# Kernel optimization log

Hardware: AMD Instinct MI355X
Metric: run time of the kernel (lower is better)

The kernel has to match this reference:

```python
"""Hybrid bidirectional encoder trunk: DEPTH layers, each a parallel-branch token mixer
(grouped-query attention with per-head q/k RMSNorm and 2-D axial rotary positions, plus a
chunked gMLP spatial-gating branch) merged by per-channel sigmoid gates, followed by a gated
MLP with a centred depthwise convolution. The same parameters process two request groups.

Inputs:  x_prompt (BATCH, SEQ, D_MODEL), x_sample (DEC_BATCH, DEC_SEQ, D_MODEL), weights.
Outputs: (y_prompt (BATCH, SEQ, D_MODEL), y_sample (DEC_BATCH, DEC_SEQ, D_MODEL)).
"""
import math
import jax, jax.numpy as jnp
from jax import lax
import numpy as np

D_MODEL = 1024
BATCH = 4
SEQ = 8192
DEPTH = 4
DEC_BATCH = 32
DEC_SEQ = 2048

GRID_W = 64
HEAD_DIM = 64
N_Q_HEADS = 8
N_KV_HEADS = 2
Q_PER_KV = N_Q_HEADS // N_KV_HEADS
Q_WIDTH = N_Q_HEADS * HEAD_DIM
KV_WIDTH = N_KV_HEADS * HEAD_DIM
SG_GROUPS = 8
SG_GROUP_DIM = 64
SG_WIDTH = SG_GROUPS * SG_GROUP_DIM
CHUNK = 128
Q_BLOCK = 128
D_FF = 2048
CONV_W = 3
ROPE_THETA = 10000.0
EPS = 1e-6
IN_WIDTH = Q_WIDTH + 2 * KV_WIDTH + 2 * SG_WIDTH + 2 * D_MODEL


def rmsnorm(x, g):
    xf = x.astype(jnp.float32)
    y = xf * lax.rsqrt(jnp.mean(xf * xf, axis=-1, keepdims=True) + EPS)
    return (y * g.astype(jnp.float32)).astype(x.dtype)


def axial_rope_tables(seq_len, dtype):
    t = jnp.arange(seq_len)
    row = (t // GRID_W).astype(jnp.float32)
    col = (t % GRID_W).astype(jnp.float32)
    half = HEAD_DIM // 2
    freq = ROPE_THETA ** (-jnp.arange(0, half, 2, dtype=jnp.float32) / half)
    ang_r = row[:, None] * freq[None, :]
    ang_c = col[:, None] * freq[None, :]
    return (jnp.cos(ang_r).astype(dtype), jnp.sin(ang_r).astype(dtype),
            jnp.cos(ang_c).astype(dtype), jnp.sin(ang_c).astype(dtype))


def _rot_half(x, cos, sin):
    x1, x2 = jnp.split(x, 2, axis=-1)
    c = cos[:, None, :]
    s = sin[:, None, :]
    return jnp.concatenate([x1 * c - x2 * s, x1 * s + x2 * c], axis=-1)


def apply_axial_rope(x, tabs):
    cr, sr, cc, sc = tabs
    xr, xc = jnp.split(x, 2, axis=-1)
    return jnp.concatenate([_rot_half(xr, cr, sr), _rot_half(xc, cc, sc)], axis=-1)


def gqa_attention(q, k, v):
    b, s, _, d = q.shape
    nb = s // Q_BLOCK
    scale = 1.0 / math.sqrt(HEAD_DIM)
    qb = q.reshape(b, nb, Q_BLOCK, N_KV_HEADS, Q_PER_KV, d).transpose(1, 0, 2, 3, 4, 5)

    def block(qblk):
        sc = jnp.einsum('bqgrd,bkgd->bgrqk', qblk, k).astype(jnp.float32) * scale
        p = jax.nn.softmax(sc, axis=-1).astype(v.dtype)
        return jnp.einsum('bgrqk,bkgd->bqgrd', p, v)

    o = lax.map(block, qb)
    return o.transpose(1, 0, 2, 3, 4, 5).reshape(b, s, Q_WIDTH)


def spatial_gating(u, vs, sg_norm_g, sg_w, sg_b):
    b, s, _ = u.shape
    n = s // CHUNK
    vs = rmsnorm(vs, sg_norm_g).reshape(b, n, CHUNK, SG_GROUPS, SG_GROUP_DIM)
    sp = jnp.einsum('gpq,bnqgc->bnpgc', sg_w, vs) + jnp.swapaxes(sg_b, 0, 1)[:, :, None]
    return (u.reshape(b, n, CHUNK, SG_GROUPS, SG_GROUP_DIM) * sp).reshape(b, s, SG_WIDTH)


def token_mixer(h, tabs, w_in, q_norm_g, k_norm_g, sg_norm_g, sg_w, sg_b,
                w_branch_a, w_branch_b, w_mix_out):
    b, s, _ = h.shape
    z = h @ w_in
    q, k, v, u, vs, ga, gb = jnp.split(z, np.cumsum(
        [Q_WIDTH, KV_WIDTH, KV_WIDTH, SG_WIDTH, SG_WIDTH, D_MODEL]).tolist(), axis=-1)
    q = rmsnorm(q.reshape(b, s, N_Q_HEADS, HEAD_DIM), q_norm_g)
    k = rmsnorm(k.reshape(b, s, N_KV_HEADS, HEAD_DIM), k_norm_g)
    v = v.reshape(b, s, N_KV_HEADS, HEAD_DIM)
    q = apply_axial_rope(q, tabs)
    k = apply_axial_rope(k, tabs)
    ya = gqa_attention(q, k, v) @ w_branch_a
    yb = spatial_gating(jax.nn.gelu(u), jax.nn.gelu(vs), sg_norm_g, sg_w, sg_b) @ w_branch_b
    m = jax.nn.sigmoid(ga) * ya + jax.nn.sigmoid(gb) * yb
    return m @ w_mix_out


def conv_ffn(h, w_up, conv_w, conv_b, w_down):
    a = h @ w_up
    s = a.shape[1]
    ap = jnp.pad(a, ((0, 0), (CONV_W // 2, CONV_W // 2), (0, 0)))
    c = ap[:, 0:s] * conv_w[0] + ap[:, 1:s + 1] * conv_w[1] + ap[:, 2:s + 2] * conv_w[2] + conv_b
    g, val = jnp.split(c, 2, axis=-1)
    return (jax.nn.gelu(g) * val) @ w_down


def trunk(x, attn_norm_g, w_in, q_norm_g, k_norm_g, sg_norm_g, sg_w, sg_b,
          w_branch_a, w_branch_b, w_mix_out, ffn_norm_g, w_up, conv_w, conv_b,
          w_down, final_norm_g):
    tabs = axial_rope_tables(x.shape[1], x.dtype)
    for l in range(DEPTH):
        x = x + token_mixer(rmsnorm(x, attn_norm_g[l]), tabs, w_in[l], q_norm_g[l],
                            k_norm_g[l], sg_norm_g[l], sg_w[l], sg_b[l],
                            w_branch_a[l], w_branch_b[l], w_mix_out[l])
        x = x + conv_ffn(rmsnorm(x, ffn_norm_g[l]), w_up[l], conv_w[l], conv_b[l], w_down[l])
    return rmsnorm(x, final_norm_g)


def setup_inputs(seed: int = 0) -> dict:
    key = jax.random.key(seed)
    ks = jax.random.split(key, 20)
    f32 = jnp.float32

    def nrm(k, shape, fan_in):
        return jax.random.normal(k, shape, f32) * (fan_in ** -0.5)

    def gain(k, shape):
        return 1.0 + 0.02 * jax.random.normal(k, shape, f32)

    return {
        "x_prompt": jax.random.normal(ks[0], (BATCH, SEQ, D_MODEL), f32),
        "x_sample": jax.random.normal(ks[1], (DEC_BATCH, DEC_SEQ, D_MODEL), f32),
        "attn_norm_g": gain(ks[2], (DEPTH, D_MODEL)),
        "w_in": nrm(ks[3], (DEPTH, D_MODEL, IN_WIDTH), D_MODEL),
        "q_norm_g": gain(ks[4], (DEPTH, HEAD_DIM)),
        "k_norm_g": gain(ks[5], (DEPTH, HEAD_DIM)),
        "sg_norm_g": gain(ks[6], (DEPTH, SG_WIDTH)),
        "sg_w": nrm(ks[7], (DEPTH, SG_GROUPS, CHUNK, CHUNK), CHUNK),
        "sg_b": gain(ks[8], (DEPTH, SG_GROUPS, CHUNK)),
        "w_branch_a": nrm(ks[9], (DEPTH, Q_WIDTH, D_MODEL), Q_WIDTH),
        "w_branch_b": nrm(ks[10], (DEPTH, SG_WIDTH, D_MODEL), SG_WIDTH),
        "w_mix_out": nrm(ks[11], (DEPTH, D_MODEL, D_MODEL), D_MODEL),
        "ffn_norm_g": gain(ks[12], (DEPTH, D_MODEL)),
        "w_up": nrm(ks[13], (DEPTH, D_MODEL, 2 * D_FF), D_MODEL),
        "conv_w": nrm(ks[14], (DEPTH, CONV_W, 2 * D_FF), CONV_W),
        "conv_b": 0.02 * jax.random.normal(ks[15], (DEPTH, 2 * D_FF), f32),
        "w_down": nrm(ks[16], (DEPTH, D_FF, D_MODEL), D_FF),
        "final_norm_g": gain(ks[17], (D_MODEL,)),
    }


def reference(x_prompt, x_sample, attn_norm_g, w_in, q_norm_g, k_norm_g, sg_norm_g,
              sg_w, sg_b, w_branch_a, w_branch_b, w_mix_out, ffn_norm_g, w_up, conv_w,
              conv_b, w_down, final_norm_g):
    y_prompt = trunk(x_prompt, attn_norm_g, w_in, q_norm_g, k_norm_g, sg_norm_g, sg_w, sg_b,
                     w_branch_a, w_branch_b, w_mix_out, ffn_norm_g, w_up, conv_w, conv_b,
                     w_down, final_norm_g)
    y_sample = trunk(x_sample, attn_norm_g, w_in, q_norm_g, k_norm_g, sg_norm_g, sg_w, sg_b,
                     w_branch_a, w_branch_b, w_mix_out, ffn_norm_g, w_up, conv_w, conv_b,
                     w_down, final_norm_g)
    return (y_prompt, y_sample)
```

## Files before the change

kernel.hip:

```cpp
#include <hip/hip_runtime.h>
#include <hip/hip_cooperative_groups.h>
#include <hip/hip_bf16.h>
#include <cstdio>
#include <cstdint>
#include <cmath>
namespace cg = cooperative_groups;

constexpr int M_TOK = 98304, NPROMPT = 32768, SEQ_P = 8192, SEQ_S = 2048;
constexpr int DMOD = 1024, INW = 3840, DFF = 2048, NLAYER = 4;
constexpr float EPS = 1e-6f;
constexpr float C2 = 0.125f * 1.4426950408889634f;

#define LAS __attribute__((address_space(3)))
typedef unsigned short bf16_t;
typedef short bf16x8 __attribute__((ext_vector_type(8)));
typedef float f32x4 __attribute__((ext_vector_type(4)));
typedef float f32x2 __attribute__((ext_vector_type(2)));
typedef unsigned u32x4 __attribute__((ext_vector_type(4)));
typedef unsigned u32x2 __attribute__((ext_vector_type(2)));

typedef __bf16 bf16x2_t_ __attribute__((ext_vector_type(2)));
__device__ __forceinline__ unsigned cvt_pk_bf16(float lo, float hi) { f32x2 v = {lo, hi}; bf16x2_t_ b = __builtin_convertvector(v, bf16x2_t_); return __builtin_bit_cast(unsigned, b); }
__device__ __forceinline__ float bf_lo(unsigned w) { return __uint_as_float(w << 16); }
__device__ __forceinline__ float bf_hi(unsigned w) { return __uint_as_float(w & 0xffff0000u); }
// ... 171 lines not shown
#pragma unroll
                            for (int n = 0; n < 2; ++n) { const f32x4 v = acc[ai][bj][m][n]; sq += (v.x * v.x + v.y * v.y) + (v.z * v.z + v.w * v.w); }
                        sq += __shfl_xor(sq, 16); sq += __shfl_xor(sq, 32);
                        const float rn = __builtin_amdgcn_rsqf(sq * (1.0f / 64.0f) + EPS) * osc;
                        const int pcol = (t0 + j) & 63;
                        const f32x4 cc0 = *(const f32x4*)(rope + (pcol * 16 + 4 * fq) * 2), cc1 = *(const f32x4*)(rope + (pcol * 16 + 4 * fq) * 2 + 4);
#pragma unroll
                        for (int bj = 0; bj < 2; ++bj) {
                            const f32x4 t0v = bj == 0 ? rr0 : cc0, t1v = bj == 0 ? rr1 : cc1;
                            const f32x4 x1 = acc[ai][bj][m][0] * gv[bj][0] * rn, x2 = acc[ai][bj][m][1] * gv[bj][1] * rn;
                            const f32x4 cs = (f32x4){t0v.x, t0v.z, t1v.x, t1v.z}, sn = (f32x4){t0v.y, t0v.w, t1v.y, t1v.w};
                            const f32x4 o1 = x1 * cs - x2 * sn, o2 = x1 * sn + x2 * cs;
                            u32x2 w1, w2; w1.x = cvt_pk_bf16(o1.x, o1.y); w1.y = cvt_pk_bf16(o1.z, o1.w); w2.x = cvt_pk_bf16(o2.x, o2.y); w2.y = cvt_pk_bf16(o2.z, o2.w);
                            bf16_t* p = dst + (size_t)j * pitch + 32 * bj + 4 * fq;
                            *(u32x2*)p = w1; *(u32x2*)(p + 16) = w2;
                        }
                    }
            } else {
                bf16_t* dst = Vb + (size_t)t0 * 128 + (wc - 2) * 64;
#pragma unroll
                for (int ai = 0; ai < 2; ++ai)
#pragma unroll
                    for (int m = 0; m < 4; ++m)
#pragma unroll
                        for (int bj = 0; bj < 2; ++bj)
#pragma unroll
                            for (int n = 0; n < 2; ++n) { const f32x4 v = acc[ai][bj][m][n]; u32x2 w; w.x = cvt_pk_bf16(v.x, v.y); w.y = cvt_pk_bf16(v.z, v.w);
                                *(u32x2*)(dst + (size_t)(4 * ai + m) * 128 + 32 * bj + 16 * n + 4 * fq) = w; }
            }
        }
    }
};
struct EpiVS {
    const float* ss; bf16_t* VST; float* ssg;
    __device__ __forceinline__ void operator()(f32x4 (&acc)[2][2][4][2], const Unit& u, int wr, int wc, int fr, int fq) const {
        const int t0 = u.pm * 256 + wr * 128 + fr * 8;
        { float rs[8]; load_rs8(ss, t0, fq, rs, M_TOK - 1);
#pragma unroll
          for (int ai = 0; ai < 2; ++ai)
#pragma unroll
            for (int m = 0; m < 4; ++m)
#pragma unroll
                for (int bj = 0; bj < 2; ++bj)
#pragma unroll
                    for (int n = 0; n < 2; ++n) acc[ai][bj][m][n] = acc[ai][bj][m][n] * rs[4 * ai + m]; }
        const int pn = u.pn;
        {
            const int chunk = 2 * u.pm + wr;
            bf16_t* dst = VST + ((size_t)chunk * 512 + 256 * (pn - 5) + 32 * wc + 8 * fq) * 128 + 8 * fr;
#pragma unroll
            for (int ai = 0; ai < 2; ++ai)
#pragma unroll
                for (int m = 0; m < 4; ++m) {
                    float sq = 0.f;
#pragma unroll
                    for (int bj = 0; bj < 2; ++bj)
#pragma unroll
                        for (int n = 0; n < 2; ++n) { f32x4 v = acc[ai][bj][m][n]; v = (f32x4){gelu_t(v.x), gelu_t(v.y), gelu_t(v.z), gelu_t(v.w)}; acc[ai][bj][m][n] = v;
                            sq += (v.x * v.x + v.y * v.y) + (v.z * v.z + v.w * v.w); }
                    sq += __shfl_xor(sq, 16); sq += __shfl_xor(sq, 32);
                    if (fq == 0) ssg[(size_t)(t0 + 4 * ai + m) * 8 + 4 * (pn - 5) + wc] = sq;
                    asm volatile("" : "+v"(acc[ai][0][m][0]), "+v"(acc[ai][0][m][1]), "+v"(acc[ai][1][m][0]), "+v"(acc[ai][1][m][1]));
                }
#pragma unroll
            for (int bj = 0; bj < 2; ++bj)
#pragma unroll
                for (int n = 0; n < 2; ++n)
#pragma unroll
                    for (int i = 0; i < 4; ++i) {
                        u32x4 w; w.x = cvt_pk_bf16(acc[0][bj][0][n][i], acc[0][bj][1][n][i]); w.y = cvt_pk_bf16(acc[0][bj][2][n][i], acc[0][bj][3][n][i]);
                        w.z = cvt_pk_bf16(acc[1][bj][0][n][i], acc[1][bj][1][n][i]); w.w = cvt_pk_bf16(acc[1][bj][2][n][i], acc[1][bj][3][n][i]);
                        *(u32x4*)(dst + (size_t)(128 * bj + 4 * n + i) * 128) = w;
                    }
        }
    }
};
struct EpiEW {
    const float* ss; bf16_t* QU; bf16_t* GA; bf16_t* GB;
    __device__ __forceinline__ void operator()(f32x4 (&acc)[2][2][4][2], const Unit& u, int wr, int wc, int fr, int fq) const {
        const int t0 = u.pm * 256 + wr * 128 + fr * 8;
        float rs[8]; load_rs8(ss, t0, fq, rs, M_TOK - 1);
        const int pn = u.pn;
        const bool isu = pn < 5;
        bf16_t* dst = (isu ? QU + 512 + 256 * (pn - 3) : ((pn < 11) ? GA : GB) + 256 * ((pn - 7) & 3)) + (size_t)t0 * 1024 + 32 * wc + 8 * fq;
        if (isu) {
#pragma unroll
            for (int ai = 0; ai < 2; ++ai)
#pragma unroll
                for (int m = 0; m < 4; ++m)
#pragma unroll
                    for (int bj = 0; bj < 2; ++bj) { const f32x4 a = acc[ai][bj][m][0] * rs[4 * ai + m], b = acc[ai][bj][m][1] * rs[4 * ai + m]; u32x4 w;
                        w.x = cvt_pk_bf16(gelu_t(a.x), gelu_t(a.y)); w.y = cvt_pk_bf16(gelu_t(a.z), gelu_t(a.w)); w.z = cvt_pk_bf16(gelu_t(b.x), gelu_t(b.y)); w.w = cvt_pk_bf16(gelu_t(b.z), gelu_t(b.w));
                        *(u32x4*)(dst + (size_t)(4 * ai + m) * 1024 + 128 * bj) = w; }
        } else {
#pragma unroll
            for (int ai = 0; ai < 2; ++ai)
#pragma unroll
                for (int m = 0; m < 4; ++m) { const float k2 = rs[4 * ai + m] * -1.4426950409f;
#pragma unroll
                    for (int bj = 0; bj < 2; ++bj) { const f32x4 a = acc[ai][bj][m][0], b = acc[ai][bj][m][1]; u32x4 w;
#define SG_(x) __builtin_amdgcn_rcpf(1.0f + __builtin_amdgcn_exp2f((x) * k2))
                        w.x = cvt_pk_bf16(SG_(a.x), SG_(a.y)); w.y = cvt_pk_bf16(SG_(a.z), SG_(a.w)); w.z = cvt_pk_bf16(SG_(b.x), SG_(b.y)); w.w = cvt_pk_bf16(SG_(b.z), SG_(b.w));
#undef SG_
                        *(u32x4*)(dst + (size_t)(4 * ai + m) * 1024 + 128 * bj) = w; } }
        }
    }
};

struct EpiMerge {
    bf16_t* GA; const bf16_t* GB;
    __device__ __forceinline__ void operator()(f32x4 (&acc)[2][2][4][2], const Unit& u, int wr, int wc, int fr, int fq) const {
        const int t0 = u.pm * 256 + wr * 64 + fr;
        const size_t off0 = (size_t)t0 * 1024 + 256 * u.pn + 32 * wc + 8 * fq;
#pragma unroll
        for (int ai = 0; ai < 2; ++ai)
#pragma unroll
            for (int m = 0; m < 4; ++m)
#pragma unroll
                for (int bj = 0; bj < 2; ++bj) {
                    const size_t off = off0 + (size_t)(128 * ai + 16 * m) * 1024 + 128 * bj;
                    const u32x4 gb = *(const u32x4*)(GB + off);
                    f32x4 s0 = (f32x4){bf_lo(gb.x), bf_hi(gb.x), bf_lo(gb.y), bf_hi(gb.y)}, s1 = (f32x4){bf_lo(gb.z), bf_hi(gb.z), bf_lo(gb.w), bf_hi(gb.w)};
                    if (u.part == 0) {
                        const u32x4 ga = *(const u32x4*)(GA + off);
                        const f32x4 a0 = (f32x4){bf_lo(ga.x), bf_hi(ga.x), bf_lo(ga.y), bf_hi(ga.y)}, a1 = (f32x4){bf_lo(ga.z), bf_hi(ga.z), bf_lo(ga.w), bf_hi(ga.w)};
                        s0 = (f32x4){__builtin_amdgcn_rcpf(s0.x), __builtin_amdgcn_rcpf(s0.y), __builtin_amdgcn_rcpf(s0.z), __builtin_amdgcn_rcpf(s0.w)};
                        s1 = (f32x4){__builtin_amdgcn_rcpf(s1.x), __builtin_amdgcn_rcpf(s1.y), __builtin_amdgcn_rcpf(s1.z), __builtin_amdgcn_rcpf(s1.w)};
                        acc[ai][bj][m][0] = acc[ai][bj][m][0] * (a0 * s0); acc[ai][bj][m][1] = acc[ai][bj][m][1] * (a1 * s1);
                    } else {
                        const f32x4 v0 = acc[ai][bj][m][0] * s0, v1 = acc[ai][bj][m][1] * s1; u32x4 w;
                        w.x = cvt_pk_bf16(v0.x, v0.y); w.y = cvt_pk_bf16(v0.z, v0.w); w.z = cvt_pk_bf16(v1.x, v1.y); w.w = cvt_pk_bf16(v1.z, v1.w);
                        *(u32x4*)(GA + off) = w;
                    }
                }
    }
};

struct EpiRes {
    const float* xp; const float* xs; int first; float* out; bf16_t* xb; float* ss; int bb; int wout;
    __device__ __forceinline__ void operator()(f32x4 (&acc)[2][2][4][2], const Unit& u, int wr, int wc, int fr, int fq) const {
        const int t0 = u.pm * 256 + wr * 64 + fr;
        const int col0 = 256 * u.pn + 32 * wc + 8 * fq;
        const float* bp0 = first ? ((t0 < NPROMPT) ? xp + (size_t)t0 * 1024 : xs + (size_t)(t0 - NPROMPT) * 1024) : out + (size_t)t0 * 1024;
#pragma unroll
        for (int ai = 0; ai < 2; ++ai)
#pragma unroll
            for (int m = 0; m < 4; ++m) {
                const int j = 128 * ai + 16 * m; float sq = 0.f;
#pragma unroll
                for (int bj = 0; bj < 2; ++bj) {
                    const size_t o = (size_t)j * 1024 + col0 + 128 * bj;
                    f32x4 a, b;
                    if (bb) { const u32x4 w = *(const u32x4*)(xb + (size_t)t0 * 1024 + o);
                        a = (f32x4){bf_lo(w.x), bf_hi(w.x), bf_lo(w.y), bf_hi(w.y)}; b = (f32x4){bf_lo(w.z), bf_hi(w.z), bf_lo(w.w), bf_hi(w.w)}; }
                    else { a = *(const f32x4*)(bp0 + o); b = *(const f32x4*)(bp0 + o + 4); }
                    a = a + acc[ai][bj][m][0]; b = b + acc[ai][bj][m][1];
                    if (wout) { float* op = out + (size_t)t0 * 1024 + o; *(f32x4*)op = a; *(f32x4*)(op + 4) = b; }
                    u32x4 w; w.x = cvt_pk_bf16(a.x, a.y); w.y = cvt_pk_bf16(a.z, a.w); w.z = cvt_pk_bf16(b.x, b.y); w.w = cvt_pk_bf16(b.z, b.w);
                    *(u32x4*)(xb + (size_t)t0 * 1024 + o) = w;
                    sq += (a.x * a.x + a.y * a.y) + (a.z * a.z + a.w * a.w) + (b.x * b.x + b.y * b.y) + (b.z * b.z + b.w * b.w);
                }
                sq += __shfl_xor(sq, 16); sq += __shfl_xor(sq, 32);
                if (fq == 0) ss[(size_t)(t0 + j) * 16 + 4 * u.pn + wc] = sq;
            }
    }
};

struct EpiUp {
    const float* ss; const float* cw; const float* cb; bf16_t* H2;
    __device__ __forceinline__ void operator()(f32x4 (&acc)[2][2][4][2], const Unit& u, int wr, int wc, int fr, int fq) const {
        const int t0 = u.pm * 252 - 1 + wr * 126 + fr * 8;
        { float rs[8]; load_rs8(ss, t0, fq, rs, M_TOK - 1);
#pragma unroll
          for (int ai = 0; ai < 2; ++ai)
#pragma unroll
            for (int m = 0; m < 4; ++m)
#pragma unroll
                for (int bj = 0; bj < 2; ++bj)
#pragma unroll
                    for (int n = 0; n < 2; ++n) acc[ai][bj][m][n] = acc[ai][bj][m][n] * rs[4 * ai + m]; }
        unsigned vmask = 0, smask = 0, emask = 0;
#pragma unroll
        for (int j = 0; j < 8; ++j) { const int t = t0 + j, loc = fr * 8 + j;
            if (loc >= 1 && loc <= 126 && t < M_TOK) vmask |= 1u << j;
            const int sm = (t < NPROMPT) ? (SEQ_P - 1) : (SEQ_S - 1);
            if ((t & sm) == 0) smask |= 1u << j;
            if ((t & sm) == sm) emask |= 1u << j; }
#pragma unroll
        for (int n = 0; n < 2; ++n) {
            const int cg_ = 128 * u.pn + 32 * wc + 8 * fq + 4 * n;
            const f32x4 w0g = *(const f32x4*)(cw + cg_), w1g = *(const f32x4*)(cw + 4096 + cg_), w2g = *(const f32x4*)(cw + 8192 + cg_), bg = *(const f32x4*)(cb + cg_);
            const f32x4 w0v = *(const f32x4*)(cw + 2048 + cg_), w1v = *(const f32x4*)(cw + 4096 + 2048 + cg_), w2v = *(const f32x4*)(cw + 8192 + 2048 + cg_), bv = *(const f32x4*)(cb + 2048 + cg_);
            float h[8][4];
#pragma unroll
            for (int i = 0; i < 4; ++i) {
                float ag[8], av[8];
#pragma unroll
                for (int j = 0; j < 8; ++j) { ag[j] = acc[j >> 2][0][j & 3][n][i]; av[j] = acc[j >> 2][1][j & 3][n][i]; }
                const float lg = dpp_shr1(ag[7]), rg = dpp_shl1(ag[0]), lv = dpp_shr1(av[7]), rv = dpp_shl1(av[0]);
#pragma unroll
                for (int j = 0; j < 8; ++j) {
                    float Lg = j == 0 ? lg : ag[j == 0 ? 0 : j - 1], Rg = j == 7 ? rg : ag[j == 7 ? 7 : j + 1];
                    float Lv = j == 0 ? lv : av[j == 0 ? 0 : j - 1], Rv = j == 7 ? rv : av[j == 7 ? 7 : j + 1];
                    if ((smask >> j) & 1u) { Lg = 0.f; Lv = 0.f; }
                    if ((emask >> j) & 1u) { Rg = 0.f; Rv = 0.f; }
                    const float cgv = w0g[i] * Lg + w1g[i] * ag[j] + w2g[i] * Rg + bg[i];
                    const float cvv = w0v[i] * Lv + w1v[i] * av[j] + w2v[i] * Rv + bv[i];
                    h[j][i] = gelu_t(cgv) * cvv;
                }
            }
#pragma unroll
            for (int j = 0; j < 8; ++j) if ((vmask >> j) & 1u) { u32x2 w; w.x = cvt_pk_bf16(h[j][0], h[j][1]); w.y = cvt_pk_bf16(h[j][2], h[j][3]);
                *(u32x2*)(H2 + (size_t)(t0 + j) * 2048 + cg_) = w; }
        }
    }
};
// ... 208 lines not shown
constexpr size_t MiB = 1u << 20;
constexpr size_t WL_IN = 0, WL_A = WL_IN + (size_t)INW * 1024, WL_B = WL_A + 1024 * 512, WL_MIX = WL_B + 1024 * 512, WL_UP = WL_MIX + 1024 * 1024,
                 WL_DOWN = WL_UP + 4096 * 1024, WL_SG = WL_DOWN + 1024 * 2048, WL_SIZE = WL_SG + 8 * 128 * 128;
static_assert(WL_SIZE * 2 * NLAYER <= 95 * MiB, "weights region");
constexpr size_t WS_ROPE = 0, WS_W = 1 * MiB, WS_XB = 96 * MiB + 4096, WS_QU = 289 * MiB, WS_K = 481 * MiB, WS_V = 505 * MiB, WS_VST = 529 * MiB,
                 WS_GA = 625 * MiB, WS_GB = 817 * MiB, WS_H2 = 625 * MiB, WS_SS = 1009 * MiB, WS_SSG = 1015 * MiB, WS_END = 1018 * MiB;
constexpr int LDS_BYTES = 147456, SG_SCR_OFF = 135168, BARST_OFF = 140288;
constexpr size_t WS_BAR = 65536, BAR_BYTES = 16384;


#define XB_TMO      128
#define XB_XCNT(j)  (256  + 64 * (j))
#define XB_XSUB(j)  (1280 + 64 * (j))
#define XB_XGEN(j)  (2304 + 64 * (j))
#define XB_TOP      3328
#define XB_TOPGEN   3392
#define XCD_BAR_WORDS 3456
#define XB_SPIN_CAP (1u << 22)
__device__ __forceinline__ unsigned xb_ld(unsigned* p)              { return __hip_atomic_load(p, __ATOMIC_RELAXED, __HIP_MEMORY_SCOPE_AGENT); }
__device__ __forceinline__ unsigned xb_add(unsigned* p, unsigned v) { return __hip_atomic_fetch_add(p, v, __ATOMIC_RELAXED, __HIP_MEMORY_SCOPE_AGENT); }
__device__ __forceinline__ unsigned xb_xcc_id() { return (unsigned)__builtin_amdgcn_s_getreg((3 << 11) | 20) & 0xFu; }
#define XB_SPIN(cond, bar) do { unsigned _sp = 0; while (cond) { __builtin_amdgcn_s_sleep(1); \
    if ((++_sp & 255u) == 0u) { if (xb_ld(&(bar)[XB_TMO])) break; if (_sp > XB_SPIN_CAP) { atomicAdd(&(bar)[XB_TMO], 1u); break; } } } } while (0)
struct XcdBarrier { unsigned* bar; unsigned x; volatile LAS unsigned* st; };
__device__ __forceinline__ XcdBarrier xcd_barrier_post(unsigned* bar, volatile LAS unsigned* st) {
    XcdBarrier b; b.bar = bar; b.x = xb_xcc_id(); b.st = st;
    if (threadIdx.x == 0) (void)xb_add(&bar[XB_XCNT(b.x)], 1u);
    return b;
}
__device__ __forceinline__ void xcd_barrier_complete(unsigned* bar, unsigned x, unsigned& nloc, unsigned& nx) {
    const unsigned G = gridDim.x * gridDim.y * gridDim.z;
    unsigned sum, cnt, mine, sp = 0u;
    for (;;) {
        sum = 0u; cnt = 0u; mine = 0u;
#pragma unroll
        for (unsigned j = 0; j < 16; ++j) { const unsigned c = xb_ld(&bar[XB_XCNT(j)]); sum += c; cnt += (c > 0u) ? 1u : 0u; mine = (j == x) ? c : mine; }
        if (sum == G) break;
        __builtin_amdgcn_s_sleep(1);
        if ((++sp & 255u) == 0u) { if (xb_ld(&bar[XB_TMO])) break; if (sp > XB_SPIN_CAP) { atomicAdd(&bar[XB_TMO], 1u); break; } }
    }
    nloc = mine > 0u ? mine : 1u; nx = cnt > 0u ? cnt : 1u;
}
__device__ __forceinline__ void xcd_barrier(const XcdBarrier& b) {
    asm volatile("s_waitcnt vmcnt(0)" ::: "memory");
    __syncthreads();
    if (threadIdx.x == 0) {
        unsigned* bar = b.bar;
        __builtin_amdgcn_s_waitcnt(0);
        unsigned nloc = b.st[0], nx = b.st[1];
        if (nloc == 0u) { xcd_barrier_complete(bar, b.x, nloc, nx); b.st[0] = nloc; b.st[1] = nx; }
        const unsigned old = xb_add(&bar[XB_XSUB(b.x)], 1u);
        const unsigned gen = old / nloc;
        if (old + 1u == (gen + 1u) * nloc) {
            __builtin_amdgcn_fence(__ATOMIC_RELEASE, "agent");
            asm volatile("s_waitcnt vmcnt(0)" ::: "memory");
            const unsigned og = xb_add(&bar[XB_TOP], 1u);
            const unsigned tg = og / nx;
            if (og + 1u == (tg + 1u) * nx) xb_add(&bar[XB_TOPGEN], 1u);
            else XB_SPIN(xb_ld(&bar[XB_TOPGEN]) == tg, bar);
            __builtin_amdgcn_fence(__ATOMIC_ACQUIRE, "agent");
            xb_add(&bar[XB_XGEN(b.x)], 1u);
            asm volatile("s_waitcnt vmcnt(0)" ::: "memory");
        } else {
            XB_SPIN(xb_ld(&bar[XB_XGEN(b.x)]) == gen, bar);
            __builtin_amdgcn_fence(__ATOMIC_ACQUIRE, "agent");
            asm volatile("s_waitcnt vmcnt(0)" ::: "memory");
        }
    }
    __syncthreads();
}

struct Args { const float* in[18]; float* out; unsigned char* ws; int ph_lo, ph_hi; };

__device__ __forceinline__ float wave_sum(float v) {
#pragma unroll
    for (int o = 1; o < 64; o <<= 1) v += __shfl_xor(v, o);
    return v;
}
__device__ __forceinline__ int invperm32(int cc) { return 16 * ((cc >> 2) & 1) + 4 * (cc >> 3) + (cc & 3); }
__device__ __forceinline__ int map_plain(int n) { return (n & ~31) + invperm32(n & 31); }
__device__ __forceinline__ int map_in(int n) {
    if (n < 512) { const int pn = n >> 8, hh = (n >> 6) & 3, d = n & 63; return 256 * pn + 128 * (d >> 5) + 32 * hh + (d & 31); }
    if (n < 768) { const int c = n - 512, isv = c >> 7, head = (c >> 6) & 1, d = c & 63, wc = 2 * isv + head; return 512 + 128 * (d >> 5) + 32 * wc + (d & 31); }
    return map_plain(n);
}
__device__ __forceinline__ int map_up(int n) { const int bj = n >> 11, c = n & 2047, pn = c >> 7, r = c & 127; return 256 * pn + 128 * bj + (r & ~31) + invperm32(r & 31); }

template <int MAP>
__device__ __forceinline__ void transpose_item(const float* W, const float* g, int K, int N, bf16_t* WT, LAS float* scr, int item, int lane) {
    const int nblk = N / 32, kb = item / nblk, nb = item % nblk, k0 = 64 * kb, n0 = 32 * nb;
#pragma unroll 8
    for (int i = 0; i < 32; ++i) { const int kk = 2 * i + (lane >> 5); float v = W[(size_t)(k0 + kk) * N + n0 + (lane & 31)]; if (g) v *= g[k0 + kk]; scr[kk * 33 + (lane & 31)] = v; }
    asm volatile("s_waitcnt lgkmcnt(0)" ::: "memory");
    const int c = lane & 7;
#pragma unroll
    for (int j = 0; j < 4; ++j) { const int n = (lane >> 3) + 8 * j; const LAS float* s = scr + (8 * c) * 33 + n;
        u32x4 o; o.x = cvt_pk_bf16(s[0 * 33], s[1 * 33]); o.y = cvt_pk_bf16(s[2 * 33], s[3 * 33]); o.z = cvt_pk_bf16(s[4 * 33], s[5 * 33]); o.w = cvt_pk_bf16(s[6 * 33], s[7 * 33]);
        const int nn = n0 + n; const int row = MAP == 0 ? map_plain(nn) : (MAP == 1 ? map_in(nn) : map_up(nn));
        *(u32x4*)(WT + (size_t)row * K + k0 + 8 * c) = o; }
    asm volatile("s_waitcnt lgkmcnt(0)" ::: "memory");
}

__device__ __forceinline__ void sincos_tab(float x, float& c, float& s) {
    const float n = rintf(x * 0.63661977236758134308f);
    float r = fmaf(-n, 1.5703125f, x); r = fmaf(-n, 4.83751296997070312500e-4f, r); r = fmaf(-n, 7.5497899548918821e-8f, r);
    const float r2 = r * r;
    const float sp = r + r * r2 * (-1.0f / 6 + r2 * (1.0f / 120 + r2 * (-1.0f / 5040 + r2 * (1.0f / 362880))));
    const float cp = 1.0f + r2 * (-0.5f + r2 * (1.0f / 24 + r2 * (-1.0f / 720 + r2 * (1.0f / 40320 + r2 * (-1.0f / 3628800)))));
    const int q = ((int)n) & 3;
    s = (q == 0) ? sp : (q == 1) ? cp : (q == 2) ? -sp : -cp;
    c = (q == 0) ? cp : (q == 1) ? -sp : (q == 2) ? -cp : sp;
}

__device__ __forceinline__ void sg_unit(int ch, int g, const bf16_t* VST, const float* ssg, const bf16_t* Wg, const float* sgb, const float* gsg, bf16_t* QU, LAS float* scr, int lane) {
    asm volatile("" : "+v"(lane));
    const int fr = lane & 15, fq = lane >> 4;
#pragma unroll
    for (int hh = 0; hh < 2; ++hh) { const int p = lane + 64 * hh; const float* sp = ssg + (size_t)(ch * 128 + p) * 8; const f32x4 a = *(const f32x4*)sp, b = *(const f32x4*)(sp + 4);
        const float s = ((a.x + a.y) + (a.z + a.w)) + ((b.x + b.y) + (b.z + b.w)); scr[p] = __builtin_amdgcn_rsqf(s * (1.0f / 512.0f) + EPS); }
    asm volatile("s_waitcnt lgkmcnt(0)" ::: "memory");
    f32x4 acc[8][4];
#pragma unroll
    for (int pt = 0; pt < 8; ++pt)
#pragma unroll
        for (int ct = 0; ct < 4; ++ct) acc[pt][ct] = (f32x4){0.f, 0.f, 0.f, 0.f};
    const bf16_t* vbase = VST + ((size_t)ch * 512 + g * 64) * 128;
    const bf16_t* wbase = Wg + (size_t)g * 128 * 128;
#pragma unroll 1
    for (int kk = 0; kk < 4; ++kk) {
        const int k0 = kk * 32 + 8 * fq;
        bf16x8 af[4];
#pragma unroll
        for (int ct = 0; ct < 4; ++ct) af[ct] = *(const bf16x8*)(vbase + (size_t)(ct * 16 + fr) * 128 + k0);
        float r[8];
#pragma unroll
        for (int e = 0; e < 8; ++e) r[e] = scr[k0 + e];
#pragma unroll
        for (int pt = 0; pt < 8; ++pt) {
            const u32x4 w = *(const u32x4*)(wbase + (size_t)(pt * 16 + fr) * 128 + k0);
            u32x4 ws; ws.x = cvt_pk_bf16(bf_lo(w.x) * r[0], bf_hi(w.x) * r[1]); ws.y = cvt_pk_bf16(bf_lo(w.y) * r[2], bf_hi(w.y) * r[3]);
            ws.z = cvt_pk_bf16(bf_lo(w.z) * r[4], bf_hi(w.z) * r[5]); ws.w = cvt_pk_bf16(bf_lo(w.w) * r[6], bf_hi(w.w) * r[7]);
            const bf16x8 bfz = __builtin_bit_cast(bf16x8, ws);
#pragma unroll
            for (int ct = 0; ct < 4; ++ct) acc[pt][ct] = __builtin_amdgcn_mfma_f32_16x16x32_bf16(af[ct], bfz, acc[pt][ct], 0, 0, 0);
        }
    }
    f32x4 gs[4];
#pragma unroll
    for (int ct = 0; ct < 4; ++ct) gs[ct] = *(const f32x4*)(gsg + g * 64 + ct * 16 + 4 * fq);
#pragma unroll
    for (int pt = 0; pt < 8; ++pt) {
        const int p = pt * 16 + fr; const float b = sgb[g * 128 + p];
        bf16_t* up = QU + (size_t)(ch * 128 + p) * 1024 + 512 + g * 64 + 4 * fq;
#pragma unroll
        for (int ct = 0; ct < 4; ++ct) {
            const u32x2 uu = *(const u32x2*)(up + ct * 16);
            const f32x4 sp = acc[pt][ct] * gs[ct] + b;
            u32x2 w; w.x = cvt_pk_bf16(bf_lo(uu.x) * sp.x, bf_hi(uu.x) * sp.y); w.y = cvt_pk_bf16(bf_lo(uu.y) * sp.z, bf_hi(uu.y) * sp.w);
            *(u32x2*)(up + ct * 16) = w;
        }
    }
    asm volatile("s_waitcnt lgkmcnt(0)" ::: "memory");
}

__global__ void __launch_bounds__(NWAVES * 64, 2) fwd_megakernel(Args args) {
    extern __shared__ __attribute__((aligned(16))) unsigned char lds[];
// ... 14 lines not shown
    const float* conv_w = args.in[14]; const float* conv_b = args.in[15]; const float* w_down = args.in[16]; const float* final_norm_g = args.in[17];
    float* out = args.out;
    float* rope = (float*)(ws + WS_ROPE);
    bf16_t* Wall = (bf16_t*)(ws + WS_W);
    bf16_t* XB = (bf16_t*)(ws + WS_XB); bf16_t* QU = (bf16_t*)(ws + WS_QU); bf16_t* KB = (bf16_t*)(ws + WS_K); bf16_t* VB = (bf16_t*)(ws + WS_V);
    bf16_t* VST = (bf16_t*)(ws + WS_VST); bf16_t* GA = (bf16_t*)(ws + WS_GA); bf16_t* GB = (bf16_t*)(ws + WS_GB); bf16_t* H2 = (bf16_t*)(ws + WS_H2);
    float* SSQ = (float*)(ws + WS_SS); float* SSG = (float*)(ws + WS_SSG);

    for (int p = args.ph_lo; p < args.ph_hi; ++p) {
    if (p > args.ph_lo) { if (p == 1) GRID_SYNC(); else xcd_barrier(xbar); }
    int tid_ = threadIdx.x; asm volatile("" : "+v"(tid_));
    const int tid = tid_, lane = tid & 63, wave = __builtin_amdgcn_readfirstlane(tid >> 6);
    const int gw = vcu * NWAVES + wave;
    if (p == 0) {
        LAS float* scr = (LAS float*)(L + wave * 16384);
        constexpr int I_IN = 16 * (INW / 32), I_A = 8 * 32, I_MIX = 16 * 32, I_UP = 16 * 128, I_DOWN = 32 * 32, I_L = I_IN + 2 * I_A + I_MIX + I_UP + I_DOWN;
        for (int it = gw; it < I_L * NLAYER; it += NGW) {
            const int l = it / I_L; int r = it % I_L; bf16_t* wl = Wall + (size_t)l * WL_SIZE;
            if (r < I_IN) { transpose_item<1>(w_in + (size_t)l * 1024 * INW, attn_norm_g + l * 1024, 1024, INW, wl + WL_IN, scr, r, lane); continue; } r -= I_IN;
            if (r < I_A) { transpose_item<0>(w_branch_a + (size_t)l * 512 * 1024, nullptr, 512, 1024, wl + WL_A, scr, r, lane); continue; } r -= I_A;
            if (r < I_A) { transpose_item<0>(w_branch_b + (size_t)l * 512 * 1024, nullptr, 512, 1024, wl + WL_B, scr, r, lane); continue; } r -= I_A;
            if (r < I_MIX) { transpose_item<0>(w_mix_out + (size_t)l * 1024 * 1024, nullptr, 1024, 1024, wl + WL_MIX, scr, r, lane); continue; } r -= I_MIX;
            if (r < I_UP) { transpose_item<2>(w_up + (size_t)l * 1024 * 4096, ffn_norm_g + l * 1024, 1024, 4096, wl + WL_UP, scr, r, lane); continue; } r -= I_UP;
            transpose_item<0>(w_down + (size_t)l * 2048 * 1024, nullptr, 2048, 1024, wl + WL_DOWN, scr, r, lane);
        }
        for (int i = gw * 64 + lane; i < NLAYER * 8 * 128 * 128 / 4; i += NGW * 64) {
            const int l = i / (8 * 128 * 128 / 4), r = i % (8 * 128 * 128 / 4);
            const f32x4 v = *(const f32x4*)(sg_w + (size_t)l * 131072 + (size_t)r * 4);
            u32x2 w; w.x = cvt_pk_bf16(v.x, v.y); w.y = cvt_pk_bf16(v.z, v.w);
            *(u32x2*)(Wall + (size_t)l * WL_SIZE + WL_SG + (size_t)r * 4) = w;
        }
        for (int i = gw * 64 + lane; i < 128 * 16; i += NGW * 64) {
            const int pos = i >> 4, f = i & 15; float fr_ = 1.0f; for (int k = 0; k < f; ++k) fr_ *= 0.56234132519034907f;
            float c, s; sincos_tab((float)pos * fr_, c, s); rope[2 * i] = c; rope[2 * i + 1] = s;
        }
        for (int i = gw * 64 + lane; i < 257 * 128; i += NGW * 64) {
            const int r = i / 128, c = i % 128; const long row = (r == 0) ? -1 : (long)M_TOK + r - 1;
            *(u32x4*)(XB + row * 1024 + c * 8) = (u32x4){0u, 0u, 0u, 0u};
        }
        for (int m0 = gw; m0 < M_TOK; m0 += 2 * NGW) {
            const int nr = (m0 + NGW < M_TOK) ? 2 : 1;
            f32x4 v[2][4]; float sq[2];
#pragma unroll
            for (int r = 0; r < 2; ++r) { const int m = (r < nr) ? m0 + r * NGW : m0;
                const float* xr = (m < NPROMPT) ? x_prompt + (size_t)m * 1024 : x_sample + (size_t)(m - NPROMPT) * 1024; float s = 0.f;
#pragma unroll
                for (int j = 0; j < 4; ++j) { v[r][j] = *(const f32x4*)(xr + 4 * lane + 256 * j); s += (v[r][j].x * v[r][j].x + v[r][j].y * v[r][j].y) + (v[r][j].z * v[r][j].z + v[r][j].w * v[r][j].w); }
                sq[r] = s; }
#pragma unroll
            for (int r = 0; r < 2; ++r) if (r < nr) { const int m = m0 + r * NGW; const float s = wave_sum(sq[r]);
#pragma unroll
                for (int j = 0; j < 4; ++j) { u32x2 w; w.x = cvt_pk_bf16(v[r][j].x, v[r][j].y); w.y = cvt_pk_bf16(v[r][j].z, v[r][j].w); *(u32x2*)(XB + (size_t)m * 1024 + 4 * lane + 256 * j) = w; }
                if (lane < 16) SSQ[(size_t)m * 16 + lane] = (lane == 0) ? s : 0.f; }
        }
    }
    else if (p < N_PHASES - 1) {
        const int l = (p - 1) / 6, k = (p - 1) % 6;
        const bf16_t* wl = Wall + (size_t)l * WL_SIZE;
        if (k == 0) {
            pg8::Gemm g{XB, wl + WL_IN, 1024, 1024, 1024, 0, 0, 256, 128, 0};
            { pg8::StaticOrder S; S.init(M_TOK / 256, 3, 1, G, bx, 0); S.rev = (5 * l + 1) & 1;
              pg8::EpiQKV E{SSQ, q_norm_g + l * 64, k_norm_g + l * 64, rope, QU, KB, VB};
              pg8::gemm_phase<pg8::EpiQKV, 1>(L, g, S, E); }
            { pg8::StaticOrder S; S.init(M_TOK / 256, 2, 1, G, bx, 5); S.rev = (5 * l + 1) & 1;
              pg8::EpiVS E{SSQ, VST, SSG};
              pg8::gemm_phase<pg8::EpiVS, 1>(L, g, S, E); }
            { pg8::StaticOrder S; S.init(M_TOK / 256, 10, 1, G, bx, 3, 2, 7); S.rev = (5 * l + 1) & 1;
              pg8::EpiEW E{SSQ, QU, GA, GB};
              pg8::gemm_phase<pg8::EpiEW, 1>(L, g, S, E); }
        }
        else if (k == 1) {
            LAS float* scr = (LAS float*)(L + SG_SCR_OFF) + wave * 128;
            for (int u = gw; u < 768 * 8; u += NGW)
                sg_unit(u >> 3, u & 7, VST, SSG, wl + WL_SG, sg_b + l * 1024, sg_norm_g + l * 512, QU, scr, lane);
            for (int u = bx; u < 3072; u += G) {
                const int i = u >> 8, c = u & 255, x = c & 7, w = c >> 3;
                long rowbase; int seq, h, q0;
                if (i < 4) { const int idx = w * 4 + i; rowbase = (long)(x >> 1) * SEQ_P; seq = SEQ_P; h = (x & 1) * 4 + (idx >> 5); q0 = (idx & 31) * 256; }
                else { const int pair = 8 * x + (i - 4); rowbase = (long)NPROMPT + (long)(pair >> 1) * SEQ_S; seq = SEQ_S; h = (pair & 1) * 4 + (w >> 3); q0 = (w & 7) * 256; }
                attn_body::attn_unit<8>(rowbase, seq, h, q0, (const attn_body::bf16*)QU, (const attn_body::bf16*)KB, (const attn_body::bf16*)VB, (attn_body::bf16*)QU, (char*)lds);
            }
        }
        else if (k == 2) {
            pg8::Gemm g{QU, wl + WL_A, 1024, 512, 512, 512 * 2, (long)(WL_B - WL_A) * 2, 256, 0, 0};
            pg8::StaticOrder S; S.init(M_TOK / 256, 4, 2, G, bx); S.rev = (5 * l + 2) & 1;
            pg8::EpiMerge E{GA, GB};
            pg8::gemm_phase<pg8::EpiMerge, 2>(L, g, S, E);
        }
        else if (k == 3) {
            pg8::Gemm g{GA, wl + WL_MIX, 1024, 1024, 1024, 0, 0, 256, 0, 0};
            pg8::StaticOrder S; S.init(M_TOK / 256, 4, 1, G, bx); S.rev = (5 * l + 3) & 1;
            pg8::EpiRes E{x_prompt, x_sample, 0, out, XB, SSQ, 1, 0};
            pg8::gemm_phase<pg8::EpiRes, 1>(L, g, S, E);
        }
        else if (k == 4) {
            pg8::Gemm g{XB, wl + WL_UP, 1024, 1024, 1024, 0, 0, 252, 126, -1};
            pg8::StaticOrder S; S.init((M_TOK + 251) / 252, 16, 1, G, bx); S.rev = (5 * l + 4) & 1;
            pg8::EpiUp E{SSQ, conv_w + (size_t)l * 3 * 4096, conv_b + (size_t)l * 4096, H2};
            pg8::gemm_phase<pg8::EpiUp, 1>(L, g, S, E);
        }
        else {
            pg8::Gemm g{H2, wl + WL_DOWN, 2048, 2048, 2048, 0, 0, 256, 0, 0};
            pg8::StaticOrder S; S.init(M_TOK / 256, 4, 1, G, bx); S.rev = (5 * l + 5) & 1;
            pg8::EpiRes E{x_prompt, x_sample, 0, out, XB, SSQ, 1, 0};
            pg8::gemm_phase<pg8::EpiRes, 1>(L, g, S, E);
        }
    } else
    {
        f32x4 gv[4];
#pragma unroll
        for (int j = 0; j < 4; ++j) gv[j] = *(const f32x4*)(final_norm_g + 4 * lane + 256 * j);
        for (int m = gw; m < M_TOK; m += 2 * NGW) {
            const int m2 = (m + NGW < M_TOK) ? m + NGW : m;
            float* xr = out + (size_t)m * 1024; float* xr2 = out + (size_t)m2 * 1024;
            const bf16_t* br = XB + (size_t)m * 1024; const bf16_t* br2 = XB + (size_t)m2 * 1024;
            const float sp = (lane < 16) ? SSQ[(size_t)m * 16 + lane] : 0.f, sp2 = (lane < 16) ? SSQ[(size_t)m2 * 16 + lane] : 0.f;
            f32x4 v[4], w[4];
#pragma unroll
            for (int j = 0; j < 4; ++j) { const u32x2 p = *(const u32x2*)(br + 4 * lane + 256 * j), q = *(const u32x2*)(br2 + 4 * lane + 256 * j);
                v[j] = (f32x4){bf_lo(p.x), bf_hi(p.x), bf_lo(p.y), bf_hi(p.y)}; w[j] = (f32x4){bf_lo(q.x), bf_hi(q.x), bf_lo(q.y), bf_hi(q.y)}; }
            const float rs = __builtin_amdgcn_rsqf(wave_sum(sp) * (1.0f / DMOD) + EPS), rs2 = __builtin_amdgcn_rsqf(wave_sum(sp2) * (1.0f / DMOD) + EPS);
#pragma unroll
            for (int j = 0; j < 4; ++j) { *(f32x4*)(xr + 4 * lane + 256 * j) = v[j] * gv[j] * rs; if (m2 != m) *(f32x4*)(xr2 + 4 * lane + 256 * j) = w[j] * gv[j] * rs2; }
        }
    }
    }
}

extern "C" void kernel_launch(void* const* d_in, const int* in_sizes, int n_in, void* d_out, int out_size, void* d_ws, size_t ws_size, hipStream_t stream) {
    static int grid = 0;
    if (grid == 0) {
        if (n_in != 18 || out_size != M_TOK * DMOD || ws_size < WS_END) { fprintf(stderr, "kernel_launch: unexpected shapes (n_in %d out %d ws %zu)\n", n_in, out_size, ws_size); grid = -1; return; }
        int dev = 0, cus = 0, per_cu = 0;
        (void)hipGetDevice(&dev); (void)hipDeviceGetAttribute(&cus, hipDeviceAttributeMultiprocessorCount, dev);
        (void)hipFuncSetAttribute((const void*)fwd_megakernel, hipFuncAttributeMaxDynamicSharedMemorySize, LDS_BYTES);
        (void)hipOccupancyMaxActiveBlocksPerMultiprocessor(&per_cu, (const void*)fwd_megakernel, NWAVES * 64, LDS_BYTES);
        if (per_cu < 1) { fprintf(stderr, "kernel_launch: occupancy query says %d blocks/CU\n", per_cu); per_cu = 1; }
        (void)hipGetLastError();
        grid = cus * 1;
    }
    if (grid < 0) return;
    (void)hipMemsetAsync((char*)d_ws + WS_BAR, 0, BAR_BYTES, stream);
    Args a{};
    for (int i = 0; i < 18; ++i) a.in[i] = (const float*)d_in[i];
    a.out = (float*)d_out; a.ws = (unsigned char*)d_ws;
    if (N_LAUNCH_MODE == 0) {
        a.ph_lo = 0; a.ph_hi = N_PHASES;
        void* params[] = {&a};
        hipError_t e = hipLaunchCooperativeKernel((const void*)fwd_megakernel, dim3(grid), dim3(NWAVES * 64), params, LDS_BYTES, stream);
        if (e != hipSuccess) fprintf(stderr, "cooperative launch failed: %s (grid %d)\n", hipGetErrorString(e), grid);
    } else {
        for (int p = 0; p < N_PHASES; ++p) { a.ph_lo = p; a.ph_hi = p + 1;
            hipLaunchKernelGGL(fwd_megakernel, dim3(grid), dim3(NWAVES * 64), LDS_BYTES, stream, a); }
    }
}
```

Baseline: 14.92 ms.

## Precompute gate ratio in gating epilogue and interleave gate weight columns

The elementwise epilogue now interleaves the two sigmoid gate outputs in one tile via a new weight-column mapping. It stores sigmoid(a) and the ratio sigmoid(b)/sigmoid(a)-style term, so the merge epilogue reads only one gate buffer per part and no longer needs a reciprocal or a second load. The merge GEMM's part order is swapped so branch B is computed first, scaled by the precomputed ratio and stored, then branch A accumulates with its own gate. This cuts memory traffic and math in the merge stage, at the cost of changing the weight layout and the rounding of the stored gate ratio.

```diff
diff --git a/kernel.hip b/kernel.hip
--- a/kernel.hip
+++ b/kernel.hip
@@ -277,7 +277,7 @@
         float rs[8]; load_rs8(ss, t0, fq, rs, M_TOK - 1);
         const int pn = u.pn;
         const bool isu = pn < 5;
-        bf16_t* dst = (isu ? QU + 512 + 256 * (pn - 3) : ((pn < 11) ? GA : GB) + 256 * ((pn - 7) & 3)) + (size_t)t0 * 1024 + 32 * wc + 8 * fq;
+        bf16_t* dst = QU + 512 + 256 * (pn - 3) + (size_t)t0 * 1024 + 32 * wc + 8 * fq;
         if (isu) {
 #pragma unroll
             for (int ai = 0; ai < 2; ++ai)
@@ -288,16 +288,19 @@
                         w.x = cvt_pk_bf16(gelu_t(a.x), gelu_t(a.y)); w.y = cvt_pk_bf16(gelu_t(a.z), gelu_t(a.w)); w.z = cvt_pk_bf16(gelu_t(b.x), gelu_t(b.y)); w.w = cvt_pk_bf16(gelu_t(b.z), gelu_t(b.w));
                         *(u32x4*)(dst + (size_t)(4 * ai + m) * 1024 + 128 * bj) = w; }
         } else {
+            bf16_t* da = GA + (size_t)t0 * 1024 + 128 * (pn - 7) + 32 * wc + 8 * fq; bf16_t* db = GB + (size_t)t0 * 1024 + 128 * (pn - 7) + 32 * wc + 8 * fq;
 #pragma unroll
             for (int ai = 0; ai < 2; ++ai)
 #pragma unroll
-                for (int m = 0; m < 4; ++m) { const float k2 = rs[4 * ai + m] * -1.4426950409f;
-#pragma unroll
-                    for (int bj = 0; bj < 2; ++bj) { const f32x4 a = acc[ai][bj][m][0], b = acc[ai][bj][m][1]; u32x4 w;
-#define SG_(x) __builtin_amdgcn_rcpf(1.0f + __builtin_amdgcn_exp2f((x) * k2))
-                        w.x = cvt_pk_bf16(SG_(a.x), SG_(a.y)); w.y = cvt_pk_bf16(SG_(a.z), SG_(a.w)); w.z = cvt_pk_bf16(SG_(b.x), SG_(b.y)); w.w = cvt_pk_bf16(SG_(b.z), SG_(b.w));
-#undef SG_
-                        *(u32x4*)(dst + (size_t)(4 * ai + m) * 1024 + 128 * bj) = w; } }
+                for (int m = 0; m < 4; ++m) { const float k2 = rs[4 * ai + m] * -1.4426950409f; u32x4 wa, wb; float sa[8], rt[8];
+#pragma unroll
+                    for (int n = 0; n < 2; ++n)
+#pragma unroll
+                        for (int i = 0; i < 4; ++i) { const float ea = 1.0f + __builtin_amdgcn_exp2f(acc[ai][0][m][n][i] * k2), eb = 1.0f + __builtin_amdgcn_exp2f(acc[ai][1][m][n][i] * k2);
+                            sa[4 * n + i] = __builtin_amdgcn_rcpf(ea); rt[4 * n + i] = ea * __builtin_amdgcn_rcpf(eb); }
+                    wa.x = cvt_pk_bf16(sa[0], sa[1]); wa.y = cvt_pk_bf16(sa[2], sa[3]); wa.z = cvt_pk_bf16(sa[4], sa[5]); wa.w = cvt_pk_bf16(sa[6], sa[7]);
+                    wb.x = cvt_pk_bf16(rt[0], rt[1]); wb.y = cvt_pk_bf16(rt[2], rt[3]); wb.z = cvt_pk_bf16(rt[4], rt[5]); wb.w = cvt_pk_bf16(rt[6], rt[7]);
+                    *(u32x4*)(da + (size_t)(4 * ai + m) * 1024) = wa; *(u32x4*)(db + (size_t)(4 * ai + m) * 1024) = wb; }
         }
     }
 };
@@ -307,6 +310,7 @@
     __device__ __forceinline__ void operator()(f32x4 (&acc)[2][2][4][2], const Unit& u, int wr, int wc, int fr, int fq) const {
         const int t0 = u.pm * 256 + wr * 64 + fr;
         const size_t off0 = (size_t)t0 * 1024 + 256 * u.pn + 32 * wc + 8 * fq;
+        const bf16_t* src = (u.part == 0) ? GB : (const bf16_t*)GA;
 #pragma unroll
         for (int ai = 0; ai < 2; ++ai)
 #pragma unroll
@@ -314,19 +318,12 @@
 #pragma unroll
                 for (int bj = 0; bj < 2; ++bj) {
                     const size_t off = off0 + (size_t)(128 * ai + 16 * m) * 1024 + 128 * bj;
-                    const u32x4 gb = *(const u32x4*)(GB + off);
-                    f32x4 s0 = (f32x4){bf_lo(gb.x), bf_hi(gb.x), bf_lo(gb.y), bf_hi(gb.y)}, s1 = (f32x4){bf_lo(gb.z), bf_hi(gb.z), bf_lo(gb.w), bf_hi(gb.w)};
-                    if (u.part == 0) {
-                        const u32x4 ga = *(const u32x4*)(GA + off);
-                        const f32x4 a0 = (f32x4){bf_lo(ga.x), bf_hi(ga.x), bf_lo(ga.y), bf_hi(ga.y)}, a1 = (f32x4){bf_lo(ga.z), bf_hi(ga.z), bf_lo(ga.w), bf_hi(ga.w)};
-                        s0 = (f32x4){__builtin_amdgcn_rcpf(s0.x), __builtin_amdgcn_rcpf(s0.y), __builtin_amdgcn_rcpf(s0.z), __builtin_amdgcn_rcpf(s0.w)};
-                        s1 = (f32x4){__builtin_amdgcn_rcpf(s1.x), __builtin_amdgcn_rcpf(s1.y), __builtin_amdgcn_rcpf(s1.z), __builtin_amdgcn_rcpf(s1.w)};
-                        acc[ai][bj][m][0] = acc[ai][bj][m][0] * (a0 * s0); acc[ai][bj][m][1] = acc[ai][bj][m][1] * (a1 * s1);
-                    } else {
-                        const f32x4 v0 = acc[ai][bj][m][0] * s0, v1 = acc[ai][bj][m][1] * s1; u32x4 w;
-                        w.x = cvt_pk_bf16(v0.x, v0.y); w.y = cvt_pk_bf16(v0.z, v0.w); w.z = cvt_pk_bf16(v1.x, v1.y); w.w = cvt_pk_bf16(v1.z, v1.w);
-                        *(u32x4*)(GA + off) = w;
-                    }
+                    const u32x4 g = *(const u32x4*)(src + off);
+                    const f32x4 s0 = (f32x4){bf_lo(g.x), bf_hi(g.x), bf_lo(g.y), bf_hi(g.y)}, s1 = (f32x4){bf_lo(g.z), bf_hi(g.z), bf_lo(g.w), bf_hi(g.w)};
+                    const f32x4 v0 = acc[ai][bj][m][0] * s0, v1 = acc[ai][bj][m][1] * s1;
+                    if (u.part == 0) { acc[ai][bj][m][0] = v0; acc[ai][bj][m][1] = v1; }
+                    else { u32x4 w; w.x = cvt_pk_bf16(v0.x, v0.y); w.y = cvt_pk_bf16(v0.z, v0.w); w.z = cvt_pk_bf16(v1.x, v1.y); w.w = cvt_pk_bf16(v1.z, v1.w);
+                        *(u32x4*)(GA + off) = w; }
                 }
     }
 };
@@ -701,6 +698,8 @@
 __device__ __forceinline__ int map_in(int n) {
     if (n < 512) { const int pn = n >> 8, hh = (n >> 6) & 3, d = n & 63; return 256 * pn + 128 * (d >> 5) + 32 * hh + (d & 31); }
     if (n < 768) { const int c = n - 512, isv = c >> 7, head = (c >> 6) & 1, d = c & 63, wc = 2 * isv + head; return 512 + 128 * (d >> 5) + 32 * wc + (d & 31); }
+    if (n >= 1792) { const int bj = (n >= 2816) ? 1 : 0, c = n - 1792 - 1024 * bj, r = c & 127;
+        return 1792 + 256 * (c >> 7) + 128 * bj + (r & ~31) + invperm32(r & 31); }
     return map_plain(n);
 }
 __device__ __forceinline__ int map_up(int n) { const int bj = n >> 11, c = n & 2047, pn = c >> 7, r = c & 127; return 256 * pn + 128 * bj + (r & ~31) + invperm32(r & 31); }
@@ -881,7 +880,7 @@
             }
         }
         else if (k == 2) {
-            pg8::Gemm g{QU, wl + WL_A, 1024, 512, 512, 512 * 2, (long)(WL_B - WL_A) * 2, 256, 0, 0};
+            pg8::Gemm g{QU + 512, wl + WL_B, 1024, 512, 512, -512 * 2, -(long)(WL_B - WL_A) * 2, 256, 0, 0};
             pg8::StaticOrder S; S.init(M_TOK / 256, 4, 2, G, bx); S.rev = (5 * l + 2) & 1;
             pg8::EpiMerge E{GA, GB};
             pg8::gemm_phase<pg8::EpiMerge, 2>(L, g, S, E);
```

After: 14.84 ms. About the same (-0.5%).
